# Performance work log

Hardware: AMD Instinct MI355X
Metric: run time of the kernel (lower is better)

The kernel has to match this reference:

```python
import jax
import jax.numpy as jnp
from jax import lax

D_MODEL = 2048
BATCH = 4
SEQ = 2048
DEPTH = 1

GRID_W = 64
CTX_LEN = 256
HGRN_HEADS = 8
HGRN_HEAD_DIM = 128
HGRN_WIDTH = HGRN_HEADS * HGRN_HEAD_DIM
HGRN_CHUNK = 64
NA_HEADS = 8
NA_HEAD_DIM = 128
NA_WIDTH = NA_HEADS * NA_HEAD_DIM
WIN_R = 8
WIN_C = 16
ROPE_THETA = 10000.0
FFN_HIDDEN = 5632
CONV_W = 3
N_MOD = 6
EPS = 1e-6
IN_COLS = 5 * HGRN_WIDTH + 3 * NA_WIDTH + 2 * D_MODEL


def rmsnorm(x, g):
    xf = x.astype(jnp.float32)
    y = xf * lax.rsqrt(jnp.mean(xf * xf, axis=-1, keepdims=True) + EPS)
    return (y * g.astype(jnp.float32)).astype(x.dtype)


def modulate(h, shift, scale):
    return h * (1.0 + scale) + shift


def split_heads(t, n_heads):
    return t.reshape(t.shape[:-1] + (n_heads, t.shape[-1] // n_heads))


def split_columns(p):
    sizes = (HGRN_WIDTH,) * 5 + (NA_WIDTH,) * 3 + (D_MODEL, D_MODEL)
    outs, off = [], 0
    for s in sizes:
        outs.append(p[..., off:off + s])
        off += s
    return outs


def hgrn2_chunk_scan(q, logf, k, v, s0):
    bsz, L, nh, d = q.shape
    nc = L // HGRN_CHUNK

    def to_chunks(t):
        return t.reshape(bsz, nc, HGRN_CHUNK, nh, d).transpose(1, 0, 3, 2, 4)

    causal = jnp.tril(jnp.ones((HGRN_CHUNK, HGRN_CHUNK), dtype=bool))[:, :, None]

    def step(S, inp):
        qc, gc, kc, vc = inp
        cum = jnp.cumsum(gc, axis=2)
        o_inter = jnp.einsum('bhtk,bhkv->bhtv', qc * jnp.exp(cum), S)
        diff = cum[:, :, :, None, :] - cum[:, :, None, :, :]
        decay = jnp.where(causal, jnp.exp(jnp.where(causal, diff, 0.0)), 0.0)
        scores = jnp.einsum('bhtk,bhsk,bhtsk->bhts', qc, kc, decay)
        o_intra = jnp.einsum('bhts,bhsv->bhtv', scores, vc)
        last = cum[:, :, -1:, :]
        S_new = jnp.exp(last[:, :, 0, :])[..., None] * S + jnp.einsum('bhsk,bhsv->bhkv', kc * jnp.exp(last - cum), vc)
        return S_new, o_inter + o_intra

    s_fin, o = lax.scan(step, s0, (to_chunks(q), to_chunks(logf), to_chunks(k), to_chunks(v)))
    return o.transpose(1, 0, 3, 2, 4).reshape(bsz, L, nh, d), s_fin


def hgrn2_prep(q, f_logit, i_val, lb):
    f = lb + (1.0 - lb) * jax.nn.sigmoid(f_logit.astype(jnp.float32))
    return (split_heads(q.astype(jnp.float32), HGRN_HEADS),
            split_heads(jnp.log(f), HGRN_HEADS),
            split_heads(1.0 - f, HGRN_HEADS),
            split_heads(i_val.astype(jnp.float32), HGRN_HEADS))


def hgrn2_direction(ctx_in, lat_in, lb, reverse):
    ctx_t = hgrn2_prep(ctx_in[0], ctx_in[1], ctx_in[2], lb)
    lat_t = hgrn2_prep(lat_in[0], lat_in[1], lat_in[2], lb)
    if reverse:
        ctx_t = tuple(jnp.flip(t, axis=1) for t in ctx_t)
        lat_t = tuple(jnp.flip(t, axis=1) for t in lat_t)
    bsz = lat_t[0].shape[0]
    s0 = jnp.zeros((bsz, HGRN_HEADS, HGRN_HEAD_DIM, HGRN_HEAD_DIM), jnp.float32)
    o_ctx, s_ctx = hgrn2_chunk_scan(ctx_t[0], ctx_t[1], ctx_t[2], ctx_t[3], s0)
    o_lat, _ = hgrn2_chunk_scan(lat_t[0], lat_t[1], lat_t[2], lat_t[3], s_ctx)
    if reverse:
        o_ctx = jnp.flip(o_ctx, axis=1)
        o_lat = jnp.flip(o_lat, axis=1)
    return o_lat, o_ctx


def hgrn2_readout(o, g, norm_g, dtype):
    on = o * lax.rsqrt(jnp.mean(o * o, axis=-1, keepdims=True) + EPS) * norm_g.astype(jnp.float32)
    y = on.reshape(o.shape[:2] + (HGRN_WIDTH,)) * jax.nn.silu(g.astype(jnp.float32))
    return y.astype(dtype)


def qk_norm(t, g):
    tf = t.astype(jnp.float32)
    return tf * lax.rsqrt(jnp.mean(tf * tf, axis=-1, keepdims=True) + EPS) * g.astype(jnp.float32)


def axial_rope(t):
    L, d = t.shape[1], t.shape[-1]
    pos = jnp.arange(L, dtype=jnp.int32)
    row = (pos // GRID_W).astype(jnp.float32)
    col = (pos % GRID_W).astype(jnp.float32)
    half = d // 2
    nf = half // 2
    inv = ROPE_THETA ** (-jnp.arange(nf, dtype=jnp.float32) / nf)

    def rot(u, p):
        ang = p[:, None] * inv[None, :]
        cos = jnp.cos(ang)[None, :, None, :]
        sin = jnp.sin(ang)[None, :, None, :]
        u1, u2 = u[..., :nf], u[..., nf:]
        return jnp.concatenate([u1 * cos - u2 * sin, u1 * sin + u2 * cos], axis=-1)

    return jnp.concatenate([rot(t[..., :half], row), rot(t[..., half:], col)], axis=-1)


def neighbourhood_attention(q, k, v, k_ctx, v_ctx, rel_bias):
    bsz, L, nh, d = q.shape
    rows = L // GRID_W
    kr = min(WIN_R, rows)
    scale = d ** -0.5
    r = jnp.arange(rows)
    w = jnp.arange(GRID_W)
    row_start = jnp.clip(r - WIN_R // 2, 0, rows - kr)
    row_idx = row_start[:, None] + jnp.arange(kr)[None, :]
    col_start = jnp.clip(w - WIN_C // 2, 0, GRID_W - WIN_C)
    col_in = (w[None, :] >= col_start[:, None]) & (w[None, :] < col_start[:, None] + WIN_C)
    qg = q.reshape(bsz, rows, GRID_W, nh, d)
    kg = k.reshape(bsz, rows, GRID_W, nh, d)[:, row_idx]
    vg = v.reshape(bsz, rows, GRID_W, nh, d)[:, row_idx]
    s_band = jnp.einsum('brchd,brjwhd->bhrcjw', qg, kg).astype(jnp.float32) * scale
    dr = row_idx - r[:, None]
    dc = jnp.clip(w[None, :] - w[:, None], -(WIN_C - 1), WIN_C - 1)
    bias = rel_bias[:, (dr + WIN_R - 1)[:, None, :, None], (dc + WIN_C - 1)[None, :, None, :]]
    s_band = jnp.where(col_in[:, None, :], s_band + bias.astype(jnp.float32)[None], -jnp.inf)
    s_ctx = jnp.einsum('brchd,bnhd->bhrcn', qg, k_ctx).astype(jnp.float32) * scale
    n_band = kr * GRID_W
    s = jnp.concatenate([s_band.reshape(bsz, nh, rows, GRID_W, n_band), s_ctx], axis=-1)
    p = jax.nn.softmax(s, axis=-1)
    p_band = p[..., :n_band].reshape(bsz, nh, rows, GRID_W, kr, GRID_W)
    p_ctx = p[..., n_band:]
    o = jnp.einsum('bhrcjw,brjwhd->brchd', p_band, vg) + jnp.einsum('bhrcn,bnhd->brchd', p_ctx, v_ctx)
    return o.reshape(bsz, L, nh * d)


def context_attention(q, k, v):
    bsz, n, nh, d = q.shape
    s = jnp.einsum('bnhd,bmhd->bhnm', q, k).astype(jnp.float32) * (d ** -0.5)
    p = jax.nn.softmax(s, axis=-1)
    return jnp.einsum('bhnm,bmhd->bnhd', p, v).reshape(bsz, n, nh * d)


def branch_merge(y_a, y_b, gate_a, gate_b, w_a, w_b, w_o):
    z = jax.nn.sigmoid(gate_a) * (y_a @ w_a) + jax.nn.sigmoid(gate_b) * (y_b @ w_b)
    return z @ w_o


def dwconv_centred(u, w, b):
    L = u.shape[1]
    up = jnp.pad(u, ((0, 0), (1, 1), (0, 0)))
    return up[:, 0:L] * w[0] + up[:, 1:L + 1] * w[1] + up[:, 2:L + 2] * w[2] + b


def conv_ffn(h, w1, w3, cw, cb, w2):
    u = dwconv_centred(h @ w1, cw, cb)
    return (jax.nn.silu(u) * (h @ w3)) @ w2


def setup_inputs(seed: int = 0) -> dict:
    key = jax.random.key(seed)
    ks = jax.random.split(key, 24)

    def nrm(k, shape, scale):
        return jax.random.normal(k, shape, jnp.float32) * scale

    return {
        'x': nrm(ks[0], (BATCH, SEQ, D_MODEL), 1.0),
        'c': nrm(ks[1], (BATCH, D_MODEL), 1.0),
        'ctx': nrm(ks[2], (BATCH, CTX_LEN, D_MODEL), 1.0),
        'c_ctx': nrm(ks[3], (D_MODEL,), 1.0),
        'ada_w': nrm(ks[4], (DEPTH, D_MODEL, N_MOD * D_MODEL), D_MODEL ** -0.5),
        'ada_b': nrm(ks[5], (DEPTH, N_MOD * D_MODEL), 0.01),
        'norm1_g': 1.0 + nrm(ks[6], (DEPTH, D_MODEL), 0.02),
        'norm2_g': 1.0 + nrm(ks[7], (DEPTH, D_MODEL), 0.02),
        'w_in': nrm(ks[8], (DEPTH, D_MODEL, IN_COLS), D_MODEL ** -0.5),
        'hgrn_lb_logits': nrm(ks[9], (2, DEPTH + 1, HGRN_WIDTH), 0.5),
        'hgrn_norm_g': 1.0 + nrm(ks[10], (DEPTH, HGRN_HEAD_DIM), 0.02),
        'na_q_norm_g': 1.0 + nrm(ks[11], (DEPTH, NA_HEAD_DIM), 0.02),
        'na_k_norm_g': 1.0 + nrm(ks[12], (DEPTH, NA_HEAD_DIM), 0.02),
        'na_rel_bias': nrm(ks[13], (DEPTH, NA_HEADS, 2 * WIN_R - 1, 2 * WIN_C - 1), 0.1),
        'w_branch_a': nrm(ks[14], (DEPTH, HGRN_WIDTH, D_MODEL), HGRN_WIDTH ** -0.5),
        'w_branch_b': nrm(ks[15], (DEPTH, NA_WIDTH, D_MODEL), NA_WIDTH ** -0.5),
        'w_out': nrm(ks[16], (DEPTH, D_MODEL, D_MODEL), D_MODEL ** -0.5),
        'ffn_w1': nrm(ks[17], (DEPTH, D_MODEL, FFN_HIDDEN), D_MODEL ** -0.5),
        'ffn_w3': nrm(ks[18], (DEPTH, D_MODEL, FFN_HIDDEN), D_MODEL ** -0.5),
        'ffn_conv_w': nrm(ks[19], (DEPTH, CONV_W, FFN_HIDDEN), CONV_W ** -0.5),
        'ffn_conv_b': nrm(ks[20], (DEPTH, FFN_HIDDEN), 0.01),
        'ffn_w2': nrm(ks[21], (DEPTH, FFN_HIDDEN, D_MODEL), FFN_HIDDEN ** -0.5),
    }


def reference(x, c, ctx, c_ctx, ada_w, ada_b, norm1_g, norm2_g, w_in, hgrn_lb_logits, hgrn_norm_g,
              na_q_norm_g, na_k_norm_g, na_rel_bias, w_branch_a, w_branch_b, w_out,
              ffn_w1, ffn_w3, ffn_conv_w, ffn_conv_b, ffn_w2):
    lower_bounds = jnp.cumsum(jax.nn.softmax(hgrn_lb_logits.astype(jnp.float32), axis=1), axis=1)
    xc = ctx
    for l in range(DEPTH):
        last_layer = l == DEPTH - 1
        mod_l = jax.nn.silu(c) @ ada_w[l] + ada_b[l]
        mod_c = jax.nn.silu(c_ctx) @ ada_w[l] + ada_b[l]
        sh1, sc1, g1, sh2, sc2, g2 = [m[:, None, :] for m in jnp.split(mod_l, N_MOD, axis=-1)]
        sh1c, sc1c, g1c, sh2c, sc2c, g2c = jnp.split(mod_c, N_MOD, axis=-1)

        h = modulate(rmsnorm(x, norm1_g[l]), sh1, sc1)
        hc = modulate(rmsnorm(xc, norm1_g[l]), sh1c, sc1c)
        qa, fwa, fba, ia, ga, qn, kn, vn, gta, gtb = split_columns(h @ w_in[l])
        qa_c, fwa_c, fba_c, ia_c, ga_c, qn_c, kn_c, vn_c, gta_c, gtb_c = split_columns(hc @ w_in[l])

        o_lf, o_cf = hgrn2_direction((qa_c, fwa_c, ia_c), (qa, fwa, ia), lower_bounds[0, l], False)
        o_lb, o_cb = hgrn2_direction((qa_c, fba_c, ia_c), (qa, fba, ia), lower_bounds[1, l], True)
        y_a = hgrn2_readout(o_lf + o_lb, ga, hgrn_norm_g[l], x.dtype)

        q_n = axial_rope(qk_norm(split_heads(qn, NA_HEADS), na_q_norm_g[l]))
        k_n = axial_rope(qk_norm(split_heads(kn, NA_HEADS), na_k_norm_g[l]))
        v_n = split_heads(vn, NA_HEADS)
        k_c = qk_norm(split_heads(kn_c, NA_HEADS), na_k_norm_g[l])
        v_c = split_heads(vn_c, NA_HEADS)
        y_b = neighbourhood_attention(q_n, k_n, v_n, k_c, v_c, na_rel_bias[l]).astype(x.dtype)

        x_mid = x + g1 * branch_merge(y_a, y_b, gta, gtb, w_branch_a[l], w_branch_b[l], w_out[l])

        h2 = modulate(rmsnorm(x_mid, norm2_g[l]), sh2, sc2)
        x_new = x_mid + g2 * conv_ffn(h2, ffn_w1[l], ffn_w3[l], ffn_conv_w[l], ffn_conv_b[l], ffn_w2[l])

        if not last_layer:
            y_a_c = hgrn2_readout(o_cf + o_cb, ga_c, hgrn_norm_g[l], x.dtype)
            q_c = qk_norm(split_heads(qn_c, NA_HEADS), na_q_norm_g[l])
# ... rest of the reference not shown
```

## Files before the change

kernel.hip:

```cpp
#include <hip/hip_runtime.h>
#include <cstdio>
#include <cstdint>
#include <cmath>

__device__ __forceinline__ int lane_id() { int l; asm volatile("v_mbcnt_lo_u32_b32 %0, -1, 0\n\tv_mbcnt_hi_u32_b32 %0, -1, %0" : "=v"(l)); return l; }
__device__ __forceinline__ int tid_of(int wave_id) { int t = wave_id * 64 + lane_id(); asm volatile("" : "+v"(t)); return t; }
namespace pg8 {
#define PG8_LAS __attribute__((address_space(3)))
typedef unsigned short bf16_t;
typedef short bf16x8 __attribute__((ext_vector_type(8)));
typedef float f32x4 __attribute__((ext_vector_type(4)));
typedef unsigned u32x4 __attribute__((ext_vector_type(4)));
constexpr int BM = 256, BK = 64, HALF = 128, HTB = HALF * BK * 2  , STAGE_BYTES = 8 * HTB, NXCD = 8, WGM = 8;

__host__ __device__ __forceinline__ int lds_byte(int r, int c) { const int st = (r >> 4) * 2 + (c >> 5), rr = r & 15, cc = c & 31, ob = rr * 64 + cc * 2; return st * 1024 + (ob ^ (((ob >> 9) & 1) << 5)); }
__host__ __device__ __forceinline__ void stage_rc(int b, int& R, int& C) { const int st = b / 1024, sb = b % 1024, swz = sb ^ (((sb >> 9) & 1) << 5); R = (st >> 1) * 16 + swz / 64; C = (st & 1) * 32 + (swz % 64) / 2; }
__host__ __device__ __forceinline__ int perm32(int rho) { const int n = rho >> 4, i = rho & 15; return 8 * (i >> 2) + 4 * n + (i & 3); }

struct Unit { int pm, pn, br; };
struct Gemm { const bf16_t* A; const bf16_t* Bt; int M, N, K; };

struct StaticOrder {
    int nM, nN, nwg, G, c;
    __host__ __device__ void init(int M, int N, int G_, int c_) { nM = M / BM; nN = N / BM; nwg = nM * nN; G = G_; c = c_; }
// ... 560 lines not shown
#define XB_XGEN(j)  (2304 + 64 * (j))
#define XB_TOP      3328
#define XB_TOPGEN   3392
#define XCD_BAR_WORDS 3456
#define XB_SPIN_CAP (1u << 18)

__device__ __forceinline__ unsigned xb_ld(unsigned* p)              { return __hip_atomic_load(p, __ATOMIC_RELAXED, __HIP_MEMORY_SCOPE_AGENT); }
__device__ __forceinline__ unsigned xb_add(unsigned* p, unsigned v) { return __hip_atomic_fetch_add(p, v, __ATOMIC_RELAXED, __HIP_MEMORY_SCOPE_AGENT); }
__device__ __forceinline__ unsigned xb_xcc_id() { return (unsigned)__builtin_amdgcn_s_getreg((3 << 11) | 20) & 0xFu; }
#define XB_SPIN(cond, bar) do { unsigned _sp = 0; while (cond) { __builtin_amdgcn_s_sleep(1); \
    if ((++_sp & 255u) == 0u) { if (xb_ld(&(bar)[XB_TMO])) break; if (_sp > XB_SPIN_CAP) { atomicAdd(&(bar)[XB_TMO], 1u); break; } } } } while (0)

struct XcdBarrier {
    unsigned* bar; unsigned x; int wave;
    volatile LAS unsigned* st;
};

__device__ __forceinline__ XcdBarrier xcd_barrier_post(unsigned* bar, volatile LAS unsigned* st, int wave_id) {
    XcdBarrier b; b.bar = bar; b.x = xb_xcc_id(); b.st = st; b.wave = wave_id;
    if (wave_id == 0 && lane_id() == 0) (void)xb_add(&bar[XB_XCNT(b.x)], 1u);
    return b;
}
__device__ __forceinline__ void xcd_barrier_complete(unsigned* bar, unsigned x, unsigned& nloc, unsigned& nx) {
    const unsigned G = gridDim.x * gridDim.y * gridDim.z;
    unsigned sum, cnt, mine, sp = 0u;
    for (;;) {
        sum = 0u; cnt = 0u; mine = 0u;
#pragma unroll
        for (unsigned j = 0; j < 16; ++j) { const unsigned c = xb_ld(&bar[XB_XCNT(j)]); sum += c; cnt += (c > 0u) ? 1u : 0u; mine = (j == x) ? c : mine; }
        if (sum == G) break;
        __builtin_amdgcn_s_sleep(1);
        if ((++sp & 255u) == 0u) { if (xb_ld(&bar[XB_TMO])) break; if (sp > XB_SPIN_CAP) { atomicAdd(&bar[XB_TMO], 1u); break; } }
    }
    nloc = mine > 0u ? mine : 1u; nx = cnt > 0u ? cnt : 1u;
}

__device__ __forceinline__ void xcd_barrier(const XcdBarrier& b) {
    asm volatile("s_waitcnt vmcnt(0)" ::: "memory");
    __syncthreads();
    if (b.wave == 0 && lane_id() == 0) {
        unsigned* bar = b.bar;
        __builtin_amdgcn_s_waitcnt(0);
        unsigned nloc = b.st[0], nx = b.st[1];
        if (nloc == 0u) { xcd_barrier_complete(bar, b.x, nloc, nx); b.st[0] = nloc; b.st[1] = nx; }
        const unsigned old = xb_add(&bar[XB_XSUB(b.x)], 1u);
        const unsigned gen = old / nloc;
        if (old + 1u == (gen + 1u) * nloc) {
            __builtin_amdgcn_fence(__ATOMIC_RELEASE, "agent");
            asm volatile("s_waitcnt vmcnt(0)" ::: "memory");
            const unsigned og = xb_add(&bar[XB_TOP], 1u);
            const unsigned tg = og / nx;
            if (og + 1u == (tg + 1u) * nx) xb_add(&bar[XB_TOPGEN], 1u);
            else XB_SPIN(xb_ld(&bar[XB_TOPGEN]) == tg, bar);
            __builtin_amdgcn_fence(__ATOMIC_ACQUIRE, "agent");
            xb_add(&bar[XB_XGEN(b.x)], 1u);
            asm volatile("s_waitcnt vmcnt(0)" ::: "memory");
        } else {
            XB_SPIN(xb_ld(&bar[XB_XGEN(b.x)]) == gen, bar);
            __builtin_amdgcn_fence(__ATOMIC_ACQUIRE, "agent");
            asm volatile("s_waitcnt vmcnt(0)" ::: "memory");
        }
    }
    __syncthreads();
}

constexpr size_t WS_BAR = 8192;

typedef short bf16x8 __attribute__((ext_vector_type(8)));
typedef short s16x4 __attribute__((ext_vector_type(4)));

__device__ __forceinline__ bf16x8 cat8u(const u32x2 a, const u32x2 b) { const u32x4 w = (u32x4){a.x, a.y, b.x, b.y}; return __builtin_bit_cast(bf16x8, w); }
__device__ __forceinline__ bf16x8 pack_p(const f32x4 a, const f32x4 b) {
    u32x4 w; w.x = pk2(a.x, a.y); w.y = pk2(a.z, a.w); w.z = pk2(b.x, b.y); w.w = pk2(b.z, b.w);
    return __builtin_bit_cast(bf16x8, w);
}

constexpr int A_TILE = 32768, A_KOFF = 0, A_VOFF = 16384;
constexpr int A_BIAS = 4 * A_TILE;
constexpr int A_ITEM = A_BIAS + 2048;
static_assert(A_ITEM + 64 <= 145408, "attention LDS");
constexpr size_t WS_ATTCTR = 32768;
static_assert(WS_ATTCTR >= WS_BAR + XCD_BAR_WORDS * 4 && WS_ATTCTR + 8 * 256 <= WS_ROWSQ, "attn counters (8 x 256 B apart) inside ctl");
#define ATT_BAR() do { asm volatile("s_waitcnt lgkmcnt(0)" ::: "memory"); __builtin_amdgcn_s_barrier(); asm volatile("" ::: "memory"); } while (0)

__device__ __forceinline__ void phase_attn(const Params& p, LAS unsigned char* lds) {
    int tid_o = tid_of(p.wave_id);
    const int tid = tid_o, lane = tid & 63, wave = __builtin_amdgcn_readfirstlane(tid >> 6);
    const int qb = wave & 3, dh = wave >> 2, li = lane & 15, g = lane >> 4;
    const bf16* QN = (const bf16*)(p.ws + WS_QN); const bf16* KN = (const bf16*)(p.ws + WS_KN); const bf16* VT = (const bf16*)(p.ws + WS_VN);
    bf16* YB = (bf16*)p.out + (size_t)3 * ML * WA;
    unsigned* ctr = (unsigned*)(p.ws + WS_ATTCTR);
    LAS float* btab = (LAS float*)(lds + A_BIAS);
    const float scale = 0.08838834764831845f;
    int krow_l[2], kch_l[2], vrow_l[2], vch_l[2];
#pragma unroll
    for (int e = 0; e < 2; ++e) { const int pk = 2 * wave + e; krow_l[e] = 4 * pk + (lane >> 4); kch_l[e] = (lane & 15) ^ (krow_l[e] & 15);
        vrow_l[e] = 8 * pk + (lane >> 3); vch_l[e] = (lane & 7) ^ ((vrow_l[e] >> 1) & 7); }
    const int myx = (int)(xb_xcc_id() & 7u);
    int qoff = 0;
    for (;;) {
        if (tid == 0) { unsigned v = 0xffffffffu;
            while (qoff < 8) { const int qx = (myx + qoff) & 7; const unsigned n = atomicAdd(ctr + 64 * qx, 1u); if (n < 128u) { v = (unsigned)((qx + 8 * (n >> 5)) * 32 + (n & 31)); break; } ++qoff; }
            *(LAS unsigned*)(lds + A_ITEM) = v; }
        __syncthreads();
        const unsigned itu = *(LAS unsigned*)(lds + A_ITEM);
        if (itu == 0xffffffffu) break;
        const int it = (int)itu;
        const int r = it & 31, h = (it >> 5) & 7, b = it >> 8;
        const int rs = min(max(r - 4, 0), 24), ks0 = min(max(16 * qb - 8, 0), 32);
        const int cq = 16 * qb + li, cs = min(max(cq - 8, 0), 48);
        const size_t qrow = (size_t)b * SEQ + r * GRID_W + cq;
        if (tid < 15 * 31) btab[tid] = p.rel_bias[h * 465 + tid];
        bf16x8 qf[4];
#pragma unroll
        for (int ks = 0; ks < 4; ++ks) qf[ks] = *(const bf16x8*)(QN + qrow * WA + h * HD + 32 * ks + 8 * g);
        asm volatile("s_waitcnt vmcnt(0)" ::: "memory");
        const bf16* kg0 = KN + (size_t)h * HD + (size_t)krow_l[0] * WA + 8 * kch_l[0]; const bf16* kg1 = KN + (size_t)h * HD + (size_t)krow_l[1] * WA + 8 * kch_l[1];
        const bf16* vg0 = VT + ((size_t)(b * NHEAD + h) * HD + vrow_l[0]) * VT_PITCH + 8 * vch_l[0]; const bf16* vg1 = VT + ((size_t)(b * NHEAD + h) * HD + vrow_l[1]) * VT_PITCH + 8 * vch_l[1];
#define ATT_DMA(ti_) do { const int t_ = (ti_) < 12 ? (ti_) : 11; LAS unsigned char* bb_ = lds + ((ti_) & 3) * A_TILE + wave * 2048; \
            const size_t krow0 = (t_ < 8) ? ((size_t)b * SEQ + (rs + t_) * GRID_W) : ((size_t)ML + b * CTX + 64 * (t_ - 8)); \
            const int tok0 = (t_ < 8) ? ((rs + t_) * GRID_W) : (SEQ + 64 * (t_ - 8)); \
            __builtin_amdgcn_global_load_lds((const unsigned*)(kg0 + krow0 * WA), (LAS unsigned*)(bb_ + A_KOFF), 16, 0, 0); \
            __builtin_amdgcn_global_load_lds((const unsigned*)(kg1 + krow0 * WA), (LAS unsigned*)(bb_ + A_KOFF + 1024), 16, 0, 0); \
            __builtin_amdgcn_global_load_lds((const unsigned*)(vg0 + tok0), (LAS unsigned*)(bb_ + A_VOFF), 16, 0, 0); \
            __builtin_amdgcn_global_load_lds((const unsigned*)(vg1 + tok0), (LAS unsigned*)(bb_ + A_VOFF + 1024), 16, 0, 0); } while (0)
        ATT_DMA(0); ATT_DMA(1); ATT_DMA(2);
        f32x4 ot[4];
#pragma unroll
        for (int db = 0; db < 4; ++db) ot[db] = (f32x4){0.f, 0.f, 0.f, 0.f};
        float mrun = -1e30f, l = 0.f;
        const int kx = (ks0 + li) & 15, vy = (li >> 1) & 7;
        int koff[4];
#pragma unroll
        for (int ks = 0; ks < 4; ++ks) koff[ks] = A_KOFF + (ks0 + li) * 256 + (((4 * ks + g) ^ kx) << 4);
        const int vrow_off = A_VOFF + (64 * dh + li) * 128 + 8 * (g & 1);
        const int gq = g >> 1;
#pragma unroll 1
        for (int ti = 0; ti < 12; ++ti) {
            asm volatile("s_waitcnt vmcnt(8)" ::: "memory");
            ATT_BAR();
            ATT_DMA(ti + 3);
            const LAS unsigned char* tb = lds + (ti & 3) * A_TILE;
            if (ti < 8) {
                f32x4 st[2];
#pragma unroll
                for (int kb = 0; kb < 2; ++kb) { f32x4 a = (f32x4){0.f, 0.f, 0.f, 0.f};
#pragma unroll
                    for (int ks = 0; ks < 4; ++ks) a = __builtin_amdgcn_mfma_f32_16x16x32_bf16(*(const LAS bf16x8*)(tb + koff[ks] + kb * 4096), qf[ks], a, 0, 0, 0);
                    st[kb] = a; }
                const int dr = rs + ti - r + 7; float gm = -1e30f;
#pragma unroll
                for (int kb = 0; kb < 2; ++kb)
#pragma unroll
                    for (int j = 0; j < 4; ++j) { const int kcol = ks0 + 16 * kb + 4 * g + j; const bool valid = (kcol >= cs) && (kcol < cs + 16);
                        const int bi = valid ? (dr * 31 + (kcol - cq + 15)) : 0;
                        const float sv = valid ? (st[kb][j] * scale + btab[bi]) : -1e30f; st[kb][j] = sv; gm = fmaxf(gm, sv); }
                gm = fmaxf(gm, __shfl_xor(gm, 16)); gm = fmaxf(gm, __shfl_xor(gm, 32));
                const float mnew = fmaxf(mrun, gm); const float alpha = __expf(mrun - mnew); mrun = mnew; l *= alpha;
#pragma unroll
                for (int db = 0; db < 4; ++db) ot[db] = ot[db] * alpha;
#pragma unroll
                for (int kb = 0; kb < 2; ++kb)
#pragma unroll
                    for (int j = 0; j < 4; ++j) { const float sv = st[kb][j]; const float e = (sv > -1e29f) ? __expf(sv - mnew) : 0.f; st[kb][j] = e; l += e; }
                const bf16x8 pb = pack_p(st[0], st[1]);
                const int c0 = (ks0 >> 3) + gq;
#pragma unroll
                for (int db = 0; db < 4; ++db) { const LAS unsigned char* vp = tb + vrow_off + db * 2048;
                    ot[db] = __builtin_amdgcn_mfma_f32_16x16x32_bf16(cat8u(*(const LAS u32x2*)(vp + ((c0 ^ vy) << 4)), *(const LAS u32x2*)(vp + (((c0 + 2) ^ vy) << 4))), pb, ot[db], 0, 0, 0); }
            } else {
                f32x4 st[4];
#pragma unroll
                for (int kb = 0; kb < 4; ++kb) { f32x4 a = (f32x4){0.f, 0.f, 0.f, 0.f};
#pragma unroll
                    for (int ks = 0; ks < 4; ++ks) a = __builtin_amdgcn_mfma_f32_16x16x32_bf16(*(const LAS bf16x8*)(tb + A_KOFF + (16 * kb + li) * 256 + (((4 * ks + g) ^ li) << 4)), qf[ks], a, 0, 0, 0);
                    st[kb] = a * scale; }
                float gm = -1e30f;
#pragma unroll
                for (int kb = 0; kb < 4; ++kb) gm = fmaxf(fmaxf(gm, fmaxf(st[kb][0], st[kb][1])), fmaxf(st[kb][2], st[kb][3]));
                gm = fmaxf(gm, __shfl_xor(gm, 16)); gm = fmaxf(gm, __shfl_xor(gm, 32));
                const float mnew = fmaxf(mrun, gm); const float alpha = __expf(mrun - mnew); mrun = mnew; l *= alpha;
#pragma unroll
                for (int db = 0; db < 4; ++db) ot[db] = ot[db] * alpha;
#pragma unroll
                for (int kb = 0; kb < 4; ++kb)
#pragma unroll
                    for (int j = 0; j < 4; ++j) { const float e = __expf(st[kb][j] - mnew); st[kb][j] = e; l += e; }
#pragma unroll
                for (int kp2 = 0; kp2 < 2; ++kp2) { const bf16x8 pb = pack_p(st[2 * kp2], st[2 * kp2 + 1]);
                    const int c0 = 4 * kp2 + gq;
#pragma unroll
                    for (int db = 0; db < 4; ++db) { const LAS unsigned char* vp = tb + vrow_off + db * 2048;
                        ot[db] = __builtin_amdgcn_mfma_f32_16x16x32_bf16(cat8u(*(const LAS u32x2*)(vp + ((c0 ^ vy) << 4)), *(const LAS u32x2*)(vp + (((c0 + 2) ^ vy) << 4))), pb, ot[db], 0, 0, 0); } }
            }
        }
        asm volatile("s_waitcnt vmcnt(0)" ::: "memory");
        l += __shfl_xor(l, 16); l += __shfl_xor(l, 32);
        const float inv = 1.0f / l;
#pragma unroll
        for (int db = 0; db < 4; ++db) { const f32x4 o = ot[db] * inv; u32x2 w; w.x = pk2(o.x, o.y); w.y = pk2(o.z, o.w);
            *(u32x2*)(YB + qrow * WA + h * HD + 64 * dh + 16 * db + 4 * g) = w; }
#undef ATT_DMA
    }
}

constexpr int HP = 160;
constexpr int H_QH = 0, H_KH = 20480, H_KE = 40960, H_QD = 61440, H_KD = 81920;
constexpr int HP2 = 48;
constexpr int H_Q2 = 102400, H_K2 = 108544;
constexpr int PP = 144;
constexpr int H_P = 114688;
constexpr int H_T = 123904;
constexpr int H_D = 125952;
constexpr int HIMG_QD = 0, HIMG_KD = 16384, HIMG_P = 32768, HIMG_D = 40960, HIMG_BYTES = 41472;
constexpr int NCH = (CTX + SEQ) / 64;
constexpr int VP = 288;
constexpr int HPK = 136;
constexpr int SB_QD = 0, SB_KD = 20480, SB_P = 40960, SB_D = 50176, SB_V = 50688, SB_BYTES = 69120;
static_assert(2 * SB_BYTES <= 145408, "scan buffers");

__device__ __forceinline__ s16x4 lds_tr(LAS const unsigned char* p) {
    return __builtin_bit_cast(s16x4, __builtin_amdgcn_ds_read_tr16_b64_v4i16((LAS s16x4*)p));
}
__device__ __forceinline__ bf16x8 cat8(const s16x4 a, const s16x4 b) { return __builtin_shufflevector(a, b, 0, 1, 2, 3, 4, 5, 6, 7); }

__device__ __forceinline__ size_t hg_row(int dir, int b, int tau) {
    if (tau < CTX) return (size_t)ML + b * CTX + (dir == 0 ? tau : CTX - 1 - tau);
    const int t = tau - CTX; return (size_t)b * SEQ + (dir == 0 ? t : SEQ - 1 - t);
}

__device__ __forceinline__ void hgrn_prep(const Params& p, LAS unsigned char* lds, int vb, int nb) {
    int tid_o = tid_of(p.wave_id);
    const int tid = tid_o, lane = tid & 63, wave = __builtin_amdgcn_readfirstlane(tid >> 6);
    const int k = tid & 127, J = __builtin_amdgcn_readfirstlane(tid >> 7);
    const int li = lane & 15, g = lane >> 4, qq = li >> 2, pp = li & 3;
    LAS float* Tl = (LAS float*)(lds + H_T); LAS float* Dl = (LAS float*)(lds + H_D);
    float lf[16]; unsigned qv[16];
#define HG_LOADP(idx_) do { const int id_ = (idx_); const int ch_ = id_ / NCH, cc_ = id_ % NCH; const int dir_ = ch_ / (BATCH * NHEAD), b_ = (ch_ / NHEAD) % BATCH, h_ = ch_ % NHEAD; \
        const size_t row0_ = hg_row(dir_, b_, 64 * cc_ + 16 * J); const long st_ = dir_ ? -(long)WA : (long)WA; \
        const float* lfp_ = (const float*)(p.ws + (dir_ == 0 ? WS_FW : WS_FB)) + row0_ * WA + h_ * HD + k; const bf16* qp_ = (const bf16*)(p.ws + WS_QA) + row0_ * WA + h_ * HD + k; \
        _Pragma("unroll") for (int i = 0; i < 16; ++i) { lf[i] = lfp_[(long)i * st_]; qv[i] = (cc_ >= 4) ? (unsigned)qp_[(long)i * st_] : 0u; } } while (0)
    if (vb < 64 * NCH) HG_LOADP(vb);
    for (int idx = vb; idx < 64 * NCH; idx += nb) {
        const int c = idx % NCH;
        float cum[16]; float run = 0.f;
#pragma unroll
        for (int i = 0; i < 16; ++i) { run += lf[i]; cum[i] = run; }
        Tl[J * 128 + k] = run;
        ATT_BAR();
        const float T0 = Tl[k], T1 = Tl[128 + k], T2 = Tl[256 + k], T3 = Tl[384 + k];
        const float bJ = (J > 0 ? T0 : 0.f) + (J > 1 ? T1 : 0.f) + (J > 2 ? T2 : 0.f);
        const float tail = (J < 1 ? T1 : 0.f) + (J < 2 ? T2 : 0.f) + (J < 3 ? T3 : 0.f);
        const float eb = __expf(bJ), et = __expf(tail), eT = __expf(run);
        const float x2 = (J == 3) ? __expf(T2) : __expf(T1);
        float qh[16], kh[16];
#pragma unroll
        for (int i = 0; i < 16; ++i) { const float e1 = __expf(cum[i]); const float r1 = __builtin_amdgcn_rcpf(e1); const float kk = 1.0f - __expf(lf[i]);
            qh[i] = __builtin_bit_cast(float, qv[i] << 16) * e1; kh[i] = kk * r1; }
        {
            LAS unsigned char* rowp = lds + k * HP + 32 * J;
            u32x4 w0, w1;
#define HG_WRITE(OFF, EXPR) do { \
            { float v0_, v1_; \
              { const int i = 0; v0_ = (EXPR); } { const int i = 1; v1_ = (EXPR); } w0.x = pk2(v0_, v1_); \
              { const int i = 2; v0_ = (EXPR); } { const int i = 3; v1_ = (EXPR); } w0.y = pk2(v0_, v1_); \
              { const int i = 4; v0_ = (EXPR); } { const int i = 5; v1_ = (EXPR); } w0.z = pk2(v0_, v1_); \
              { const int i = 6; v0_ = (EXPR); } { const int i = 7; v1_ = (EXPR); } w0.w = pk2(v0_, v1_); \
              { const int i = 8; v0_ = (EXPR); } { const int i = 9; v1_ = (EXPR); } w1.x = pk2(v0_, v1_); \
              { const int i = 10; v0_ = (EXPR); } { const int i = 11; v1_ = (EXPR); } w1.y = pk2(v0_, v1_); \
              { const int i = 12; v0_ = (EXPR); } { const int i = 13; v1_ = (EXPR); } w1.z = pk2(v0_, v1_); \
              { const int i = 14; v0_ = (EXPR); } { const int i = 15; v1_ = (EXPR); } w1.w = pk2(v0_, v1_); } \
            *(LAS u32x4*)(OFF) = w0; *(LAS u32x4*)((OFF) + 16) = w1; } while (0)
            HG_WRITE(rowp + H_QH, qh[i]);
            HG_WRITE(rowp + H_KH, kh[i]);
            HG_WRITE(rowp + H_KE, kh[i] * eT);
            HG_WRITE(rowp + H_QD, qh[i] * eb);
            HG_WRITE(rowp + H_KD, kh[i] * (eT * et));
            if (J == 3) { HG_WRITE(lds + H_Q2 + k * HP2, qh[i] * x2); }
            if (J == 0) { HG_WRITE(lds + H_K2 + k * HP2, kh[i] * (eT * x2)); }
#undef HG_WRITE
            if (J == 3) Dl[k] = __expf(bJ + run);
        }
        if (idx + nb < 64 * NCH) HG_LOADP(idx + nb);
        ATT_BAR();
// ... 48 lines not shown
    const long ost = dir ? -(long)WA : (long)WA;
    const unsigned char* img0 = p.ws + WS_HIMG + (size_t)chain * NCH * HIMG_BYTES;
    f32x4 S[8];
#pragma unroll
    for (int i = 0; i < 8; ++i) S[i] = (f32x4){0.f, 0.f, 0.f, 0.f};
    u32x4 rq[2][2], rk[2][2], rp[2], rd[2], rv[2][2];
#define HS_LOAD(c_, set_) do { const int cc_ = (c_); const unsigned char* im_ = img0 + (size_t)cc_ * HIMG_BYTES; \
        if (cc_ >= 4) { rq[set_][0] = *(const u32x4*)(im_ + HIMG_QD + tid * 16); rq[set_][1] = *(const u32x4*)(im_ + HIMG_QD + (tid + 512) * 16); rp[set_] = *(const u32x4*)(im_ + HIMG_P + tid * 16); } \
        rk[set_][0] = *(const u32x4*)(im_ + HIMG_KD + tid * 16); rk[set_][1] = *(const u32x4*)(im_ + HIMG_KD + (tid + 512) * 16); \
        if (tid < 32) rd[set_] = *(const u32x4*)(im_ + HIMG_D + tid * 16); \
        _Pragma("unroll") for (int e = 0; e < 2; ++e) { const int idx_ = tid * 2 + e; const size_t row_ = hg_row(dir, b, 64 * cc_ + (idx_ >> 4)); rv[set_][e] = *(const u32x4*)(IA + row_ * WA + 8 * (idx_ & 15)); } } while (0)
#define HS_STORE(c_, set_) do { const int cc_ = (c_); LAS unsigned char* bb_ = lds + (cc_ & 1) * SB_BYTES; \
        if (cc_ >= 4) { *(LAS u32x4*)(bb_ + SB_QD + (tid >> 3) * HP + 16 * (tid & 7)) = rq[set_][0]; *(LAS u32x4*)(bb_ + SB_QD + ((tid >> 3) + 64) * HP + 16 * (tid & 7)) = rq[set_][1]; \
                        *(LAS u32x4*)(bb_ + SB_P + (tid >> 3) * PP + 16 * (tid & 7)) = rp[set_]; } \
        { LAS unsigned char* k0_ = bb_ + SB_KD + (tid >> 3) * HPK + 16 * (tid & 7); LAS unsigned char* k1_ = k0_ + 64 * HPK; \
          *(LAS u32x2*)k0_ = (u32x2){rk[set_][0].x, rk[set_][0].y}; *(LAS u32x2*)(k0_ + 8) = (u32x2){rk[set_][0].z, rk[set_][0].w}; *(LAS u32x2*)k1_ = (u32x2){rk[set_][1].x, rk[set_][1].y}; *(LAS u32x2*)(k1_ + 8) = (u32x2){rk[set_][1].z, rk[set_][1].w}; } \
        if (tid < 32) *(LAS u32x4*)(bb_ + SB_D + 16 * tid) = rd[set_]; \
        _Pragma("unroll") for (int e = 0; e < 2; ++e) { const int idx_ = tid * 2 + e; *(LAS u32x4*)(bb_ + SB_V + (idx_ >> 4) * VP + 16 * (idx_ & 15)) = rv[set_][e]; } } while (0)
    HS_LOAD(0, 0); HS_LOAD(1, 1);
    HS_STORE(0, 0);
    HS_LOAD(2, 0);
    ATT_BAR();
#pragma unroll 1
    for (int c2 = 0; c2 < NCH; c2 += 2) {
#pragma unroll
    for (int uu = 0; uu < 2; ++uu) { const int c = c2 + uu;
        const LAS unsigned char* bb = lds + (c & 1) * SB_BYTES;
        const bool lat = (c >= 4);
        bf16x8 vf[2];
#pragma unroll
        for (int sp = 0; sp < 2; ++sp) {
            const LAS unsigned char* vb0 = bb + SB_V + (32 * sp + 4 * g + qq) * VP + (16 * wave + 4 * pp) * 2;
            vf[sp] = cat8(lds_tr(vb0), lds_tr(vb0 + 16 * VP));
        }
        if (lat) {
            bf16x8 sb[4];
#pragma unroll
            for (int ks = 0; ks < 4; ++ks) sb[ks] = pack_p(S[2 * ks], S[2 * ks + 1]);
            bf16* orow = O + (long)hg_row(dir, b, 64 * c) * WA;
#pragma unroll
            for (int I = 0; I < 4; ++I) {
                f32x4 o = (f32x4){0.f, 0.f, 0.f, 0.f};
#pragma unroll
                for (int ks = 0; ks < 4; ++ks) {
                    const LAS unsigned char* ap = bb + SB_QD + (32 * ks + 4 * g + qq) * HP + (16 * I + 4 * pp) * 2;
                    o = __builtin_amdgcn_mfma_f32_16x16x32_bf16(cat8(lds_tr(ap), lds_tr(ap + 16 * HP)), sb[ks], o, 0, 0, 0);
                }
#pragma unroll
                for (int sp = 0; sp < 2; ++sp) {
                    if (2 * sp > I) break;
                    const LAS unsigned char* pr = bb + SB_P + (16 * I + li) * PP + (32 * sp + 4 * g) * 2;
                    const u32x2 lo = *(const LAS u32x2*)pr; u32x2 hi = (u32x2){0u, 0u};
                    if (2 * sp + 1 <= I) hi = *(const LAS u32x2*)(pr + 32);
                    o = __builtin_amdgcn_mfma_f32_16x16x32_bf16(cat8u(lo, hi), vf[sp], o, 0, 0, 0);
                }
#pragma unroll
                for (int j = 0; j < 4; ++j) orow[(long)(16 * I + 4 * g + j) * ost] = (bf16)f2bf(o[j]);
            }
        }
#pragma unroll
        for (int blk = 0; blk < 8; ++blk) {
            const f32x4 d4 = *(const LAS f32x4*)(bb + SB_D + (16 * blk + 4 * g) * 4);
            f32x4 s = S[blk] * d4;
#pragma unroll
            for (int sp = 0; sp < 2; ++sp) {
                const LAS unsigned char* kp = bb + SB_KD + (16 * blk + li) * HPK + (32 * sp + 4 * g) * 2;
                s = __builtin_amdgcn_mfma_f32_16x16x32_bf16(cat8u(*(const LAS u32x2*)kp, *(const LAS u32x2*)(kp + 32)), vf[sp], s, 0, 0, 0);
            }
            S[blk] = s;
        }
        if (c + 1 < NCH) HS_STORE(c + 1, (uu + 1) & 1);
        if (c + 3 < NCH) HS_LOAD(c + 3, (uu + 1) & 1);
        ATT_BAR();
    } }
#undef HS_LOAD
#undef HS_STORE
    __syncthreads();
}

__device__ __forceinline__ void phase_readout(const Params& p, int vb, int nb) {
    const int tid = tid_of(p.wave_id), lane = tid & 63, wave = p.wave_id;
    const bf16* OF = (const bf16*)p.out; const bf16* OB = OF + (size_t)ML * WA; const bf16* GA = (const bf16*)(p.ws + WS_GA);
    bf16* YA = (bf16*)p.out + (size_t)2 * ML * WA;
    for (int it = vb * 8 + wave; it < ML * NHEAD; it += nb * 8) {
        const int row = it / NHEAD, h = it % NHEAD; const size_t off = (size_t)row * WA + h * HD + 2 * lane;
        const unsigned a = *(const unsigned*)(OF + off), b = *(const unsigned*)(OB + off), g = *(const unsigned*)(GA + off);
        const float o0 = bflo(a) + bflo(b), o1 = bfhi(a) + bfhi(b);
        const float rstd = __builtin_amdgcn_rsqf(wave_sum(o0 * o0 + o1 * o1) * (1.0f / HD) + EPS);
        const float y0 = o0 * rstd * p.hgrn_norm_g[2 * lane] * bflo(g), y1 = o1 * rstd * p.hgrn_norm_g[2 * lane + 1] * bfhi(g);
        *(unsigned*)(YA + off) = pk2(y0, y1);
    }
}

__device__ __forceinline__ void phase_bias2(const Params& p, int vb, int nb) {
    const int tid = tid_of(p.wave_id); const float* mod = (const float*)(p.ws + WS_MOD); float* bias2 = (float*)(p.ws + WS_BIAS2);
    constexpr int NCC = 2 * FFN / 512, NKC = D_MODEL / 64;
    for (int item = vb; item < NCC * NKC; item += nb) {
        const int cc = item % NCC, kc = item / NCC; const int col = cc * 512 + tid;
        const float* W = (col < FFN) ? p.w1 + col : p.w3 + (col - FFN);
        float a0 = 0.f, a1 = 0.f, a2 = 0.f, a3 = 0.f;
#pragma unroll 8
        for (int k = kc * 64; k < kc * 64 + 64; ++k) { const float w = W[(size_t)k * FFN];
            a0 += w * mod[0 * IN_COLS + 3 * D_MODEL + k]; a1 += w * mod[1 * IN_COLS + 3 * D_MODEL + k]; a2 += w * mod[2 * IN_COLS + 3 * D_MODEL + k]; a3 += w * mod[3 * IN_COLS + 3 * D_MODEL + k]; }
        atomicAdd(bias2 + 0 * 2 * FFN + col, a0); atomicAdd(bias2 + 1 * 2 * FFN + col, a1); atomicAdd(bias2 + 2 * 2 * FFN + col, a2); atomicAdd(bias2 + 3 * 2 * FFN + col, a3);
    }
}

constexpr int LDS_MISC_OFF = 145408;
constexpr int LDS_BYTES = 146432;
static_assert(WS_BAR + XCD_BAR_WORDS * 4 <= WS_ROWSQ, "barrier words inside ctl");

#if defined(__HIP_DEVICE_COMPILE__)
#define LOAD_P() Params p; { const __attribute__((address_space(4))) Params* q_ = (const __attribute__((address_space(4))) Params*)__builtin_amdgcn_kernarg_segment_ptr(); asm volatile("" : "+s"(q_)); \
    p = *q_; p.wave_id = wave_id; } unsigned char* ws = p.ws; (void)ws
#else
#define LOAD_P() Params p = p_in; p.wave_id = wave_id; unsigned char* ws = p.ws; (void)ws
#endif
__global__ void __launch_bounds__(NTHREADS, 2) mega_fwd(Params p_in) {
    const int wave_id = __builtin_amdgcn_readfirstlane((int)(threadIdx.x >> 6));
    extern __shared__ __attribute__((aligned(16))) unsigned char lds_raw[];
    LAS unsigned char* lds = (LAS unsigned char*)lds_raw;
    const int nb = gridDim.x;
    const int vb = (nb % 8 == 0) ? ((int)(blockIdx.x % 8) * (nb / 8) + (int)(blockIdx.x / 8)) : (int)blockIdx.x;
    const int bx = blockIdx.x;
    volatile LAS unsigned* misc = (volatile LAS unsigned*)(lds + LDS_MISC_OFF);
    if (wave_id == 0) misc[lane_id()] = 0u;
    __syncthreads();
    XcdBarrier bar = xcd_barrier_post((unsigned*)(p_in.ws + WS_BAR), misc + 8, wave_id);
#define GRID_BAR() xcd_barrier(bar)

    { LOAD_P(); phase_mod(p, lds, vb, nb); __syncthreads(); phase_wconv_in(p, lds, vb * 8 + wave_id, nb * 8); }
    GRID_BAR();
    { LOAD_P(); phase_h(p, vb, nb); }
    GRID_BAR();
    { LOAD_P(); pg8::Gemm g{(const bf16*)(ws + WS_H), (const bf16*)(ws + WS_WINT), MT, IN_COLS, D_MODEL}; InProjOrder S; S.init(ML, IN_COLS, nb, bx);
      EpiInProj E{ws, lds, p.q_norm_g, p.k_norm_g}; pg8::gemm_phase<EpiInProj, InProjOrder, true, true>(lds, g, S, E, wave_id);
      const int nfree = nb - CTX_UNITS;
      if (nfree >= 64) { if (bx >= CTX_UNITS) phase_wconv_rest(p, lds, (bx - CTX_UNITS) * 8 + wave_id, nfree * 8); }
      else phase_wconv_rest(p, lds, bx * 8 + wave_id, nb * 8); }
    GRID_BAR();
    { LOAD_P(); hgrn_prep(p, lds, vb, nb); }
    GRID_BAR();
    { LOAD_P();
      if (bx < 2 * BATCH * NHEAD) hgrn_scan(p, lds, bx);
      __syncthreads();
      phase_attn(p, lds); }
    GRID_BAR();
    { LOAD_P(); phase_readout(p, vb, nb); }
    GRID_BAR();
    { LOAD_P(); pg8::Gemm g{(const bf16*)p.out + (size_t)2 * ML * WA, (const bf16*)(ws + WS_WAT), ML, D_MODEL, WA};
      MergeOrder S; S.init(ML, D_MODEL, nb, bx); S.A1 = (const bf16*)p.out + (size_t)3 * ML * WA; S.B1 = (const bf16*)(ws + WS_WBT);
      EpiMerge E{ws, (float*)(ws + WS_T1)}; pg8::gemm_phase<EpiMerge, MergeOrder, true, true>(lds, g, S, E, wave_id); }
    GRID_BAR();
    { LOAD_P(); pg8::Gemm g{(const bf16*)(ws + WS_Z), (const bf16*)(ws + WS_WOT), ML, D_MODEL, D_MODEL}; pg8::StaticOrder S; S.init(ML, D_MODEL, nb, bx);
      EpiOutProj E{ws, p.x, p.norm2_g, p.out}; pg8::gemm_phase<EpiOutProj, pg8::StaticOrder, true, true>(lds, g, S, E, wave_id); }
    GRID_BAR();
    { LOAD_P(); pg8::Gemm g{(const bf16*)(ws + WS_XMG), (const bf16*)(ws + WS_W13T), ML, 2 * FFN, D_MODEL}; pg8::StaticOrder S; S.init(ML, 2 * FFN, nb, bx);
      EpiFfnUp E{ws, lds, p.conv_w, p.conv_b}; pg8::gemm_phase<EpiFfnUp, pg8::StaticOrder, true, true>(lds, g, S, E, wave_id); }
    GRID_BAR();
    { LOAD_P(); { pg8::StaticOrder S0; S0.init(ML, D_MODEL, nb, bx); pg8::Unit u0; const int tid = tid_of(wave_id); for (int i = 0; S0.next(i, u0); ++i) halo_fix(p, u0.pm, tid); }
      asm volatile("s_waitcnt vmcnt(0)" ::: "memory"); __syncthreads();
      pg8::Gemm g{(const bf16*)(ws + WS_ACT), (const bf16*)(ws + WS_W2T), ML, D_MODEL, FFN}; pg8::StaticOrder S; S.init(ML, D_MODEL, nb, bx);
      EpiFfnDown E{ws, p.out}; pg8::gemm_phase<EpiFfnDown, pg8::StaticOrder, true, true>(lds, g, S, E, wave_id); }
#undef GRID_BAR
}

extern "C" void kernel_launch(void* const* d_in, const int* in_sizes, int n_in, void* d_out, int out_size, void* d_ws, size_t ws_size, hipStream_t stream) {
    static int grid = 0;
    if (grid == 0) {
        if (n_in != 22 || ws_size < WS_END || out_size != ML * D_MODEL) { fprintf(stderr, "kernel_launch: bad inputs (n_in %d, out %d, ws %zu, need %zu)\n", n_in, out_size, ws_size, (size_t)WS_END); grid = -1; return; }
        int dev = 0, cus = 0, per_cu = 0;
        if (hipGetDevice(&dev) != hipSuccess || hipDeviceGetAttribute(&cus, hipDeviceAttributeMultiprocessorCount, dev) != hipSuccess) { grid = -1; return; }
        if (hipFuncSetAttribute((const void*)mega_fwd, hipFuncAttributeMaxDynamicSharedMemorySize, LDS_BYTES) != hipSuccess) { fprintf(stderr, "kernel_launch: hipFuncSetAttribute failed\n"); grid = -1; return; }
// ... 13 lines not shown
```

Before: 1.384 ms.

## Share neighbourhood K/V tiles across row pairs and vectorise HGRN readout

Attention work items now cover two adjacent query rows with the full head dimension per wave, instead of one row split across two head-dim halves. The K/V band tiles loaded into LDS are shared by both rows, which cuts redundant global loads and halves the number of work items. Each wave skips band tiles outside its own row window. DMA now goes through inline-asm global_load_lds with explicit m0 handling. The HGRN readout phase is rewritten to handle a whole row per wave with 16-byte vector loads, two rows per iteration, and a cheaper 8-lane reduction. The trade-off is twice the output accumulator registers per wave and some skipped-tile imbalance between the two row waves.

```diff
diff --git a/kernel.hip b/kernel.hip
--- a/kernel.hip
+++ b/kernel.hip
@@ -666,11 +666,14 @@
 constexpr size_t WS_ATTCTR = 32768;
 static_assert(WS_ATTCTR >= WS_BAR + XCD_BAR_WORDS * 4 && WS_ATTCTR + 8 * 256 <= WS_ROWSQ, "attn counters (8 x 256 B apart) inside ctl");
 #define ATT_BAR() do { asm volatile("s_waitcnt lgkmcnt(0)" ::: "memory"); __builtin_amdgcn_s_barrier(); asm volatile("" ::: "memory"); } while (0)
+__device__ __forceinline__ void glds16(const void* gsrc, unsigned lds_dst) { unsigned keep;
+    asm volatile("s_mov_b32 %0, m0\n\ts_mov_b32 m0, %2\n\ts_nop 0\n\tglobal_load_lds_dwordx4 %1, off\n\ts_mov_b32 m0, %0" : "=&s"(keep) : "v"(gsrc), "s"(lds_dst) : "memory"); }
+__device__ __forceinline__ unsigned lds_addr(LAS const void* p) { return (unsigned)__builtin_amdgcn_readfirstlane((int)(unsigned)(unsigned long long)p); }
 
 __device__ __forceinline__ void phase_attn(const Params& p, LAS unsigned char* lds) {
     int tid_o = tid_of(p.wave_id);
     const int tid = tid_o, lane = tid & 63, wave = __builtin_amdgcn_readfirstlane(tid >> 6);
-    const int qb = wave & 3, dh = wave >> 2, li = lane & 15, g = lane >> 4;
+    const int qb = wave & 3, rw = wave >> 2, li = lane & 15, g = lane >> 4;
     const bf16* QN = (const bf16*)(p.ws + WS_QN); const bf16* KN = (const bf16*)(p.ws + WS_KN); const bf16* VT = (const bf16*)(p.ws + WS_VN);
     bf16* YB = (bf16*)p.out + (size_t)3 * ML * WA;
     unsigned* ctr = (unsigned*)(p.ws + WS_ATTCTR);
@@ -684,14 +687,16 @@
     int qoff = 0;
     for (;;) {
         if (tid == 0) { unsigned v = 0xffffffffu;
-            while (qoff < 8) { const int qx = (myx + qoff) & 7; const unsigned n = atomicAdd(ctr + 64 * qx, 1u); if (n < 128u) { v = (unsigned)((qx + 8 * (n >> 5)) * 32 + (n & 31)); break; } ++qoff; }
+            while (qoff < 8) { const int qx = (myx + qoff) & 7; const unsigned n = atomicAdd(ctr + 64 * qx, 1u); if (n < 64u) { v = (unsigned)((qx + 8 * (n >> 4)) * 16 + (n & 15)); break; } ++qoff; }
             *(LAS unsigned*)(lds + A_ITEM) = v; }
         __syncthreads();
         const unsigned itu = *(LAS unsigned*)(lds + A_ITEM);
         if (itu == 0xffffffffu) break;
         const int it = (int)itu;
-        const int r = it & 31, h = (it >> 5) & 7, b = it >> 8;
+        const int rp = it & 15, h = (it >> 4) & 7, b = it >> 7;
+        const int r = 2 * rp + rw;
         const int rs = min(max(r - 4, 0), 24), ks0 = min(max(16 * qb - 8, 0), 32);
+        const int kr0 = min(max(2 * rp - 4, 0), 24), nband = min(max(2 * rp + 1 - 4, 0), 24) + 8 - kr0, NT = nband + 4;
         const int cq = 16 * qb + li, cs = min(max(cq - 8, 0), 48);
         const size_t qrow = (size_t)b * SEQ + r * GRID_W + cq;
         if (tid < 15 * 31) btab[tid] = p.rel_bias[h * 465 + tid];
@@ -701,57 +706,57 @@
         asm volatile("s_waitcnt vmcnt(0)" ::: "memory");
         const bf16* kg0 = KN + (size_t)h * HD + (size_t)krow_l[0] * WA + 8 * kch_l[0]; const bf16* kg1 = KN + (size_t)h * HD + (size_t)krow_l[1] * WA + 8 * kch_l[1];
         const bf16* vg0 = VT + ((size_t)(b * NHEAD + h) * HD + vrow_l[0]) * VT_PITCH + 8 * vch_l[0]; const bf16* vg1 = VT + ((size_t)(b * NHEAD + h) * HD + vrow_l[1]) * VT_PITCH + 8 * vch_l[1];
-#define ATT_DMA(ti_) do { const int t_ = (ti_) < 12 ? (ti_) : 11; LAS unsigned char* bb_ = lds + ((ti_) & 3) * A_TILE + wave * 2048; \
-            const size_t krow0 = (t_ < 8) ? ((size_t)b * SEQ + (rs + t_) * GRID_W) : ((size_t)ML + b * CTX + 64 * (t_ - 8)); \
-            const int tok0 = (t_ < 8) ? ((rs + t_) * GRID_W) : (SEQ + 64 * (t_ - 8)); \
-            __builtin_amdgcn_global_load_lds((const unsigned*)(kg0 + krow0 * WA), (LAS unsigned*)(bb_ + A_KOFF), 16, 0, 0); \
-            __builtin_amdgcn_global_load_lds((const unsigned*)(kg1 + krow0 * WA), (LAS unsigned*)(bb_ + A_KOFF + 1024), 16, 0, 0); \
-            __builtin_amdgcn_global_load_lds((const unsigned*)(vg0 + tok0), (LAS unsigned*)(bb_ + A_VOFF), 16, 0, 0); \
-            __builtin_amdgcn_global_load_lds((const unsigned*)(vg1 + tok0), (LAS unsigned*)(bb_ + A_VOFF + 1024), 16, 0, 0); } while (0)
+#define ATT_DMA(ti_) do { const int t_ = (ti_) < NT ? (ti_) : NT - 1; const unsigned la_ = lds_addr(lds + ((ti_) & 3) * A_TILE + wave * 2048); \
+            const size_t krow0 = (t_ < nband) ? ((size_t)b * SEQ + (kr0 + t_) * GRID_W) : ((size_t)ML + b * CTX + 64 * (t_ - nband)); \
+            const int tok0 = (t_ < nband) ? ((kr0 + t_) * GRID_W) : (SEQ + 64 * (t_ - nband)); \
+            glds16(kg0 + krow0 * WA, la_ + A_KOFF); glds16(kg1 + krow0 * WA, la_ + A_KOFF + 1024); glds16(vg0 + tok0, la_ + A_VOFF); glds16(vg1 + tok0, la_ + A_VOFF + 1024); } while (0)
         ATT_DMA(0); ATT_DMA(1); ATT_DMA(2);
-        f32x4 ot[4];
-#pragma unroll
-        for (int db = 0; db < 4; ++db) ot[db] = (f32x4){0.f, 0.f, 0.f, 0.f};
+        f32x4 ot[8];
+#pragma unroll
+        for (int db = 0; db < 8; ++db) ot[db] = (f32x4){0.f, 0.f, 0.f, 0.f};
         float mrun = -1e30f, l = 0.f;
         const int kx = (ks0 + li) & 15, vy = (li >> 1) & 7;
         int koff[4];
 #pragma unroll
         for (int ks = 0; ks < 4; ++ks) koff[ks] = A_KOFF + (ks0 + li) * 256 + (((4 * ks + g) ^ kx) << 4);
-        const int vrow_off = A_VOFF + (64 * dh + li) * 128 + 8 * (g & 1);
+        const int vrow_off = A_VOFF + li * 128 + 8 * (g & 1);
         const int gq = g >> 1;
 #pragma unroll 1
-        for (int ti = 0; ti < 12; ++ti) {
+        for (int ti = 0; ti < NT; ++ti) {
             asm volatile("s_waitcnt vmcnt(8)" ::: "memory");
             ATT_BAR();
             ATT_DMA(ti + 3);
             const LAS unsigned char* tb = lds + (ti & 3) * A_TILE;
-            if (ti < 8) {
-                f32x4 st[2];
-#pragma unroll
-                for (int kb = 0; kb < 2; ++kb) { f32x4 a = (f32x4){0.f, 0.f, 0.f, 0.f};
-#pragma unroll
-                    for (int ks = 0; ks < 4; ++ks) a = __builtin_amdgcn_mfma_f32_16x16x32_bf16(*(const LAS bf16x8*)(tb + koff[ks] + kb * 4096), qf[ks], a, 0, 0, 0);
-                    st[kb] = a; }
-                const int dr = rs + ti - r + 7; float gm = -1e30f;
-#pragma unroll
-                for (int kb = 0; kb < 2; ++kb)
-#pragma unroll
-                    for (int j = 0; j < 4; ++j) { const int kcol = ks0 + 16 * kb + 4 * g + j; const bool valid = (kcol >= cs) && (kcol < cs + 16);
-                        const int bi = valid ? (dr * 31 + (kcol - cq + 15)) : 0;
-                        const float sv = valid ? (st[kb][j] * scale + btab[bi]) : -1e30f; st[kb][j] = sv; gm = fmaxf(gm, sv); }
-                gm = fmaxf(gm, __shfl_xor(gm, 16)); gm = fmaxf(gm, __shfl_xor(gm, 32));
-                const float mnew = fmaxf(mrun, gm); const float alpha = __expf(mrun - mnew); mrun = mnew; l *= alpha;
-#pragma unroll
-                for (int db = 0; db < 4; ++db) ot[db] = ot[db] * alpha;
-#pragma unroll
-                for (int kb = 0; kb < 2; ++kb)
-#pragma unroll
-                    for (int j = 0; j < 4; ++j) { const float sv = st[kb][j]; const float e = (sv > -1e29f) ? __expf(sv - mnew) : 0.f; st[kb][j] = e; l += e; }
-                const bf16x8 pb = pack_p(st[0], st[1]);
-                const int c0 = (ks0 >> 3) + gq;
-#pragma unroll
-                for (int db = 0; db < 4; ++db) { const LAS unsigned char* vp = tb + vrow_off + db * 2048;
-                    ot[db] = __builtin_amdgcn_mfma_f32_16x16x32_bf16(cat8u(*(const LAS u32x2*)(vp + ((c0 ^ vy) << 4)), *(const LAS u32x2*)(vp + (((c0 + 2) ^ vy) << 4))), pb, ot[db], 0, 0, 0); }
+            if (ti < nband) {
+                const int kr = kr0 + ti;
+                if (kr >= rs && kr < rs + 8) {
+                    f32x4 st[2];
+#pragma unroll
+                    for (int kb = 0; kb < 2; ++kb) { f32x4 a = (f32x4){0.f, 0.f, 0.f, 0.f};
+#pragma unroll
+                        for (int ks = 0; ks < 4; ++ks) a = __builtin_amdgcn_mfma_f32_16x16x32_bf16(*(const LAS bf16x8*)(tb + koff[ks] + kb * 4096), qf[ks], a, 0, 0, 0);
+                        st[kb] = a; }
+                    const int dr = kr - r + 7; float gm = -1e30f;
+#pragma unroll
+                    for (int kb = 0; kb < 2; ++kb)
+#pragma unroll
+                        for (int j = 0; j < 4; ++j) { const int kcol = ks0 + 16 * kb + 4 * g + j; const bool valid = (kcol >= cs) && (kcol < cs + 16);
+                            const int bi = valid ? (dr * 31 + (kcol - cq + 15)) : 0;
+                            const float sv = valid ? (st[kb][j] * scale + btab[bi]) : -1e30f; st[kb][j] = sv; gm = fmaxf(gm, sv); }
+                    gm = fmaxf(gm, __shfl_xor(gm, 16)); gm = fmaxf(gm, __shfl_xor(gm, 32));
+                    const float mnew = fmaxf(mrun, gm); const float alpha = __expf(mrun - mnew); mrun = mnew; l *= alpha;
+#pragma unroll
+                    for (int db = 0; db < 8; ++db) ot[db] = ot[db] * alpha;
+#pragma unroll
+                    for (int kb = 0; kb < 2; ++kb)
+#pragma unroll
+                        for (int j = 0; j < 4; ++j) { const float sv = st[kb][j]; const float e = (sv > -1e29f) ? __expf(sv - mnew) : 0.f; st[kb][j] = e; l += e; }
+                    const bf16x8 pb = pack_p(st[0], st[1]);
+                    const int c0 = (ks0 >> 3) + gq;
+#pragma unroll
+                    for (int db = 0; db < 8; ++db) { const LAS unsigned char* vp = tb + vrow_off + db * 2048;
+                        ot[db] = __builtin_amdgcn_mfma_f32_16x16x32_bf16(cat8u(*(const LAS u32x2*)(vp + ((c0 ^ vy) << 4)), *(const LAS u32x2*)(vp + (((c0 + 2) ^ vy) << 4))), pb, ot[db], 0, 0, 0); }
+                }
             } else {
                 f32x4 st[4];
 #pragma unroll
@@ -765,7 +770,7 @@
                 gm = fmaxf(gm, __shfl_xor(gm, 16)); gm = fmaxf(gm, __shfl_xor(gm, 32));
                 const float mnew = fmaxf(mrun, gm); const float alpha = __expf(mrun - mnew); mrun = mnew; l *= alpha;
 #pragma unroll
-                for (int db = 0; db < 4; ++db) ot[db] = ot[db] * alpha;
+                for (int db = 0; db < 8; ++db) ot[db] = ot[db] * alpha;
 #pragma unroll
                 for (int kb = 0; kb < 4; ++kb)
 #pragma unroll
@@ -774,7 +779,7 @@
                 for (int kp2 = 0; kp2 < 2; ++kp2) { const bf16x8 pb = pack_p(st[2 * kp2], st[2 * kp2 + 1]);
                     const int c0 = 4 * kp2 + gq;
 #pragma unroll
-                    for (int db = 0; db < 4; ++db) { const LAS unsigned char* vp = tb + vrow_off + db * 2048;
+                    for (int db = 0; db < 8; ++db) { const LAS unsigned char* vp = tb + vrow_off + db * 2048;
                         ot[db] = __builtin_amdgcn_mfma_f32_16x16x32_bf16(cat8u(*(const LAS u32x2*)(vp + ((c0 ^ vy) << 4)), *(const LAS u32x2*)(vp + (((c0 + 2) ^ vy) << 4))), pb, ot[db], 0, 0, 0); } }
             }
         }
@@ -782,8 +787,8 @@
         l += __shfl_xor(l, 16); l += __shfl_xor(l, 32);
         const float inv = 1.0f / l;
 #pragma unroll
-        for (int db = 0; db < 4; ++db) { const f32x4 o = ot[db] * inv; u32x2 w; w.x = pk2(o.x, o.y); w.y = pk2(o.z, o.w);
-            *(u32x2*)(YB + qrow * WA + h * HD + 64 * dh + 16 * db + 4 * g) = w; }
+        for (int db = 0; db < 8; ++db) { const f32x4 o = ot[db] * inv; u32x2 w; w.x = pk2(o.x, o.y); w.y = pk2(o.z, o.w);
+            *(u32x2*)(YB + qrow * WA + h * HD + 16 * db + 4 * g) = w; }
 #undef ATT_DMA
     }
 }
@@ -998,13 +1003,28 @@
     const int tid = tid_of(p.wave_id), lane = tid & 63, wave = p.wave_id;
     const bf16* OF = (const bf16*)p.out; const bf16* OB = OF + (size_t)ML * WA; const bf16* GA = (const bf16*)(p.ws + WS_GA);
     bf16* YA = (bf16*)p.out + (size_t)2 * ML * WA;
-    for (int it = vb * 8 + wave; it < ML * NHEAD; it += nb * 8) {
-        const int row = it / NHEAD, h = it % NHEAD; const size_t off = (size_t)row * WA + h * HD + 2 * lane;
-        const unsigned a = *(const unsigned*)(OF + off), b = *(const unsigned*)(OB + off), g = *(const unsigned*)(GA + off);
-        const float o0 = bflo(a) + bflo(b), o1 = bfhi(a) + bfhi(b);
-        const float rstd = __builtin_amdgcn_rsqf(wave_sum(o0 * o0 + o1 * o1) * (1.0f / HD) + EPS);
-        const float y0 = o0 * rstd * p.hgrn_norm_g[2 * lane] * bflo(g), y1 = o1 * rstd * p.hgrn_norm_g[2 * lane + 1] * bfhi(g);
-        *(unsigned*)(YA + off) = pk2(y0, y1);
+    f32x4 ng[4];
+#pragma unroll
+    for (int i = 0; i < 4; ++i) ng[i] = *(const f32x4*)(p.hgrn_norm_g + 16 * (lane & 7) + 4 * i);
+    const int NGW = nb * 8;
+    for (int row0 = vb * 8 + wave; row0 < ML; row0 += 2 * NGW) {
+        u32x4 a[2][2], b[2][2], gg[2][2];
+#pragma unroll
+        for (int u = 0; u < 2; ++u) { const int row = row0 + u * NGW; if (row < ML) { const size_t off = (size_t)row * WA + 16 * lane;
+            a[u][0] = *(const u32x4*)(OF + off); a[u][1] = *(const u32x4*)(OF + off + 8); b[u][0] = *(const u32x4*)(OB + off); b[u][1] = *(const u32x4*)(OB + off + 8);
+            gg[u][0] = *(const u32x4*)(GA + off); gg[u][1] = *(const u32x4*)(GA + off + 8); } }
+#pragma unroll
+        for (int u = 0; u < 2; ++u) { const int row = row0 + u * NGW; if (row < ML) { const size_t off = (size_t)row * WA + 16 * lane;
+            float o[16]; float ss = 0.f;
+#pragma unroll
+            for (int q = 0; q < 8; ++q) { const unsigned wa = a[u][q >> 2][q & 3], wb = b[u][q >> 2][q & 3]; o[2 * q] = bflo(wa) + bflo(wb); o[2 * q + 1] = bfhi(wa) + bfhi(wb); ss += o[2 * q] * o[2 * q] + o[2 * q + 1] * o[2 * q + 1]; }
+            ss += __shfl_xor(ss, 1); ss += __shfl_xor(ss, 2); ss += __shfl_xor(ss, 4);
+            const float rstd = __builtin_amdgcn_rsqf(ss * (1.0f / HD) + EPS);
+            u32x4 w[2];
+#pragma unroll
+            for (int q = 0; q < 8; ++q) { const unsigned wg = gg[u][q >> 2][q & 3];
+                w[q >> 2][q & 3] = pk2(o[2 * q] * rstd * ng[q >> 1][(2 * q) & 3] * bflo(wg), o[2 * q + 1] * rstd * ng[q >> 1][(2 * q + 1) & 3] * bfhi(wg)); }
+            *(u32x4*)(YA + off) = w[0]; *(u32x4*)(YA + off + 8) = w[1]; } }
     }
 }
 
```

Measured after the change: 1.339 ms. 3.2% less time.
